# Optimization experiments

Hardware: AMD Instinct MI355X
Metric: run time of the kernel (lower is better)

The kernel has to match this reference:

```python
"""Hybrid chunk-causal streaming-encoder block (DEPTH layers, here 1).
Per layer: RMSNorm -> one combined input projection whose columns are partitioned between
an RWKV-7 time-mixing branch (16 heads x 64) and an S5 diagonal complex state-space branch
(32 channel groups x 16 channels, 64-dim complex state per group), plus a SiLU gate path for
each branch and a per-channel sigmoid merge gate for each branch. Each branch output is
projected to D_MODEL, the two are merged by their sigmoid gates, one output projection,
residual add. A final RMSNorm closes the trunk.
Input x: (BATCH, SEQ, D_MODEL) float32. Output: (BATCH, SEQ, D_MODEL).
All mixing is causal per frame (token shift, forward recurrences), hence chunk-causal.
"""
import math
import jax, jax.numpy as jnp
from jax import lax


D_MODEL = 1024
BATCH = 4
SEQ = 8192
DEPTH = 1

CHUNK = 64
RWKV_HEADS = 16
RWKV_HEAD_DIM = 64
RWKV_WIDTH = RWKV_HEADS * RWKV_HEAD_DIM
DECAY_LORA = 64
ICLR_LORA = 64
S5_GROUPS = 32
S5_GROUP_DIM = 16
S5_WIDTH = S5_GROUPS * S5_GROUP_DIM
S5_STATE = 64
SHIFT_WIDTH = 3 * RWKV_WIDTH + DECAY_LORA + ICLR_LORA
IN_WIDTH = SHIFT_WIDTH + RWKV_WIDTH + 2 * S5_WIDTH + 2 * D_MODEL
SPLIT_POINTS = (SHIFT_WIDTH,
                SHIFT_WIDTH + RWKV_WIDTH,
                SHIFT_WIDTH + RWKV_WIDTH + S5_WIDTH,
                SHIFT_WIDTH + RWKV_WIDTH + 2 * S5_WIDTH,
                SHIFT_WIDTH + RWKV_WIDTH + 2 * S5_WIDTH + D_MODEL)
RWKV_SPLITS = (RWKV_WIDTH, 2 * RWKV_WIDTH, 3 * RWKV_WIDTH, 3 * RWKV_WIDTH + DECAY_LORA)
RMS_EPS = 1e-6
LNX_EPS = 64e-5
DT_MIN = 1e-3
DT_MAX = 1e-1


def rms_norm(x, g):
    xf = x.astype(jnp.float32)
    y = xf * lax.rsqrt(jnp.mean(xf * xf, axis=-1, keepdims=True) + RMS_EPS)
    return (y * g.astype(jnp.float32)).astype(x.dtype)


def token_shift(z):
    return jnp.pad(z, ((0, 0), (1, 0), (0, 0)))[:, :-1]


def wkv7(r, w, k, v, a, b):
    bsz, seq, nh, nd = r.shape
    n_chunks = seq // CHUNK

    def to_chunks(t):
        return jnp.moveaxis(t, 1, 0).reshape(n_chunks, CHUNK, bsz, nh, nd)

    def frame_step(S, inp):
        r_t, w_t, k_t, v_t, a_t, b_t = inp
        sa = jnp.einsum('bhij,bhj->bhi', S, a_t)
        S = S * w_t[:, :, None, :] + sa[..., None] * b_t[:, :, None, :] + v_t[..., None] * k_t[:, :, None, :]
        return S, jnp.einsum('bhij,bhj->bhi', S, r_t)

    def chunk_step(S, inp):
        return lax.scan(frame_step, S, inp)

    S0 = jnp.zeros((bsz, nh, nd, nd), jnp.float32)
    _, y = lax.scan(chunk_step, S0, (to_chunks(r), to_chunks(w), to_chunks(k),
                                      to_chunks(v), to_chunks(a), to_chunks(b)))
    return jnp.moveaxis(y.reshape(seq, bsz, nh, nd), 0, 1)


def s5_scan(u, lam_re, lam_im, log_dt, b_re, b_im, c_re, c_im, d_skip):
    f32 = jnp.float32
    lam_re = lam_re.astype(f32)
    lam_im = lam_im.astype(f32)
    dt = jnp.exp(log_dt.astype(f32))[:, None]
    mag = jnp.exp(lam_re * dt)
    ang = lam_im * dt
    ab_re = mag * jnp.cos(ang)
    ab_im = mag * jnp.sin(ang)
    den = lam_re * lam_re + lam_im * lam_im
    nr = ab_re - 1.0
    f_re = (nr * lam_re + ab_im * lam_im) / den
    f_im = (ab_im * lam_re - nr * lam_im) / den
    b_re = b_re.astype(f32)
    b_im = b_im.astype(f32)
    bb_re = f_re[..., None] * b_re - f_im[..., None] * b_im
    bb_im = f_re[..., None] * b_im + f_im[..., None] * b_re
    u_t = jnp.moveaxis(u, 1, 0)
    bu_re = jnp.einsum('lbgh,gph->lbgp', u_t, bb_re)
    bu_im = jnp.einsum('lbgh,gph->lbgp', u_t, bb_im)
    seq = u_t.shape[0]
    a_re = jnp.broadcast_to(ab_re, (seq, 1) + ab_re.shape)
    a_im = jnp.broadcast_to(ab_im, (seq, 1) + ab_im.shape)

    def combine(e1, e2):
        a1r, a1i, b1r, b1i = e1
        a2r, a2i, b2r, b2i = e2
        return (a2r * a1r - a2i * a1i,
                a2r * a1i + a2i * a1r,
                a2r * b1r - a2i * b1i + b2r,
                a2r * b1i + a2i * b1r + b2i)

    _, _, s_re, s_im = lax.associative_scan(combine, (a_re, a_im, bu_re, bu_im), axis=0)
    y = (jnp.einsum('lbgp,ghp->blgh', s_re, c_re.astype(f32))
         - jnp.einsum('lbgp,ghp->blgh', s_im, c_im.astype(f32)))
    return y + d_skip.astype(f32) * u


def setup_inputs(seed: int = 0) -> dict:
    key = jax.random.key(seed)
    ks = jax.random.split(key, 32)
    f32 = jnp.float32
    L = DEPTH

    def nrm(k, shape, scale):
        return scale * jax.random.normal(k, shape, f32)

    x = jax.random.normal(ks[0], (BATCH, SEQ, D_MODEL), f32)
    norm_g = 1.0 + nrm(ks[1], (L, D_MODEL), 0.02)
    w_in = nrm(ks[2], (L, D_MODEL, IN_WIDTH), D_MODEL ** -0.5)
    mu_shift = jax.random.uniform(ks[3], (L, SHIFT_WIDTH), f32, 0.1, 0.9)
    ratio = jnp.arange(RWKV_WIDTH, dtype=f32) / (RWKV_WIDTH - 1)
    w0 = (-7.0 + 5.0 * ratio ** 0.85 + 0.5)[None, :] + nrm(ks[4], (L, RWKV_WIDTH), 0.1)
    w_up = nrm(ks[5], (L, DECAY_LORA, RWKV_WIDTH), 0.5 * DECAY_LORA ** -0.5)
    a0 = nrm(ks[6], (L, RWKV_WIDTH), 0.1)
    a_up = nrm(ks[7], (L, ICLR_LORA, RWKV_WIDTH), 0.5 * ICLR_LORA ** -0.5)
    k_k = 0.85 + nrm(ks[8], (L, RWKV_WIDTH), 0.02)
    k_a = 1.0 + nrm(ks[9], (L, RWKV_WIDTH), 0.02)
    r_k = nrm(ks[10], (L, RWKV_HEADS, RWKV_HEAD_DIM), 0.1)
    lnx_g = 1.0 + nrm(ks[11], (L, RWKV_WIDTH), 0.02)
    lnx_b = nrm(ks[12], (L, RWKV_WIDTH), 0.02)
    n_idx = jnp.arange(S5_STATE, dtype=f32)
    lam_re = -0.5 + nrm(ks[13], (L, S5_GROUPS, S5_STATE), 0.01)
    lam_im = math.pi * n_idx[None, None, :] + nrm(ks[14], (L, S5_GROUPS, S5_STATE), 0.01)
    log_dt = jax.random.uniform(ks[15], (L, S5_GROUPS), f32, math.log(DT_MIN), math.log(DT_MAX))
    b_re = nrm(ks[16], (L, S5_GROUPS, S5_STATE, S5_GROUP_DIM), (2 * S5_GROUP_DIM) ** -0.5)
    b_im = nrm(ks[17], (L, S5_GROUPS, S5_STATE, S5_GROUP_DIM), (2 * S5_GROUP_DIM) ** -0.5)
    c_re = nrm(ks[18], (L, S5_GROUPS, S5_GROUP_DIM, S5_STATE), S5_STATE ** -0.5)
    c_im = nrm(ks[19], (L, S5_GROUPS, S5_GROUP_DIM, S5_STATE), S5_STATE ** -0.5)
    d_skip = nrm(ks[20], (L, S5_GROUPS, S5_GROUP_DIM), 0.5)
    w_glu = nrm(ks[21], (L, S5_WIDTH, 2 * S5_WIDTH), S5_WIDTH ** -0.5)
    b_glu = nrm(ks[22], (L, 2 * S5_WIDTH), 0.02)
    p_a = nrm(ks[23], (L, RWKV_WIDTH, D_MODEL), RWKV_WIDTH ** -0.5)
    p_b = nrm(ks[24], (L, S5_WIDTH, D_MODEL), S5_WIDTH ** -0.5)
    w_out = nrm(ks[25], (L, D_MODEL, D_MODEL), D_MODEL ** -0.5)
    final_g = 1.0 + nrm(ks[26], (D_MODEL,), 0.02)
    return {'x': x, 'norm_g': norm_g, 'w_in': w_in, 'mu_shift': mu_shift, 'w0': w0,
            'w_up': w_up, 'a0': a0, 'a_up': a_up, 'k_k': k_k, 'k_a': k_a, 'r_k': r_k,
            'lnx_g': lnx_g, 'lnx_b': lnx_b, 'lam_re': lam_re, 'lam_im': lam_im,
            'log_dt': log_dt, 'b_re': b_re, 'b_im': b_im, 'c_re': c_re, 'c_im': c_im,
            'd_skip': d_skip, 'w_glu': w_glu, 'b_glu': b_glu, 'p_a': p_a, 'p_b': p_b,
            'w_out': w_out, 'final_g': final_g}


def reference(x, norm_g, w_in, mu_shift, w0, w_up, a0, a_up, k_k, k_a, r_k, lnx_g, lnx_b,
              lam_re, lam_im, log_dt, b_re, b_im, c_re, c_im, d_skip, w_glu, b_glu,
              p_a, p_b, w_out, final_g):
    f32 = jnp.float32
    bsz, seq, _ = x.shape
    H, N = RWKV_HEADS, RWKV_HEAD_DIM

    def heads(t):
        return t.reshape(bsz, seq, H, N).astype(f32)

    for l in range(DEPTH):
        h = rms_norm(x, norm_g[l])
        z = h @ w_in[l]
        zs, gate_a, u, gate_b, m_a, m_b = jnp.split(z, SPLIT_POINTS, axis=-1)

        zs = zs + mu_shift[l] * (token_shift(zs) - zs)
        r, k, v, xw, xa = jnp.split(zs, RWKV_SPLITS, axis=-1)
        w_log = -jax.nn.softplus(-(w0[l] + jnp.tanh(xw) @ w_up[l]).astype(f32)) - 0.5
        decay = jnp.exp(-jnp.exp(w_log))
        iclr = jax.nn.sigmoid((a0[l] + xa @ a_up[l]).astype(f32))
        iclr_h = iclr.reshape(bsz, seq, H, N)
        kk = heads(k * k_k[l])
        kk = kk / jnp.maximum(jnp.sqrt(jnp.sum(kk * kk, axis=-1, keepdims=True)), 1e-12)
        ka = k_a[l].reshape(H, N).astype(f32)
        k_h = heads(k) * (1.0 + (iclr_h - 1.0) * ka)
        r_h = heads(r)
        v_h = heads(v)
        y = wkv7(r_h, decay.reshape(bsz, seq, H, N), k_h, v_h, -kk, kk * iclr_h)
        mu = jnp.mean(y, axis=-1, keepdims=True)
        var = jnp.mean(jnp.square(y - mu), axis=-1, keepdims=True)
        y = (y - mu) * lax.rsqrt(var + LNX_EPS)
        y = y * lnx_g[l].reshape(H, N).astype(f32) + lnx_b[l].reshape(H, N).astype(f32)
        y = y + jnp.sum(r_h * k_h * r_k[l].astype(f32), axis=-1, keepdims=True) * v_h
        y_a = y.reshape(bsz, seq, RWKV_WIDTH).astype(x.dtype) * jax.nn.silu(gate_a)

        ys = s5_scan(u.reshape(bsz, seq, S5_GROUPS, S5_GROUP_DIM).astype(f32),
                     lam_re[l], lam_im[l], log_dt[l], b_re[l], b_im[l], c_re[l], c_im[l], d_skip[l])
        ys = jax.nn.gelu(ys.reshape(bsz, seq, S5_WIDTH).astype(x.dtype))
        g1, g2 = jnp.split(ys @ w_glu[l] + b_glu[l], 2, axis=-1)
        y_b = g1 * jax.nn.sigmoid(g2) * jax.nn.silu(gate_b)

        merged = jax.nn.sigmoid(m_a) * (y_a @ p_a[l]) + jax.nn.sigmoid(m_b) * (y_b @ p_b[l])
        x = x + merged @ w_out[l]
    return rms_norm(x, final_g)
```

## Files before the change

kernel.hip:

```cpp
#include <hip/hip_runtime.h>
#include <hip/hip_cooperative_groups.h>
#include <cstdio>
#include <cstdint>
namespace cg = cooperative_groups;

#ifndef MK_MULTI
#define MK_MULTI 0
#endif

#define LAS __attribute__((address_space(3)))
typedef unsigned short bf16_t;
typedef short bf16x8 __attribute__((ext_vector_type(8)));
typedef float f32x4 __attribute__((ext_vector_type(4)));
typedef float f32x2 __attribute__((ext_vector_type(2)));
typedef unsigned u32x4 __attribute__((ext_vector_type(4)));
typedef unsigned u32x2 __attribute__((ext_vector_type(2)));

constexpr int DM = 1024, NBATCH = 4, SEQ = 8192, NTOK = NBATCH * SEQ;
constexpr int INW = 7296, INWP = 7424;
constexpr size_t MiB = (size_t)1 << 20;
constexpr size_t WS_ZR = 1 * MiB, WS_ZK = 65 * MiB, WS_ZV = 129 * MiB, WS_ZGA = 193 * MiB, WS_ZU = 257 * MiB, WS_ZGB = 289 * MiB,
                 WS_ZMA = 321 * MiB, WS_ZMB = 385 * MiB, WS_ZX = 449 * MiB;
constexpr size_t WS_WIN = 465 * MiB, WS_WGLU = 480 * MiB, WS_WPA = 481 * MiB, WS_WPB = 483 * MiB, WS_WOUT = 484 * MiB, WS_WUP = 486 * MiB,
                 WS_AUP = 486 * MiB + 256 * 1024, WS_RK = 487 * MiB, WS_SLOC = 489 * MiB, WS_SSTART = 491 * MiB, WS_S5C = 493 * MiB, WS_END = 494 * MiB;
constexpr size_t S5_AB = 0, S5_APOW = 16384, S5_BBRE = 32768, S5_BBIM = 32768 + 131072, S5_CMT = 32768 + 262144  ;
constexpr size_t WS_IC = WS_ZU;
constexpr size_t WS_EE = WS_ZMB;
constexpr size_t WS_INVN = WS_SLOC;
constexpr size_t WS_YA = WS_ZR;
constexpr size_t WS_OB = WS_ZV;
constexpr size_t WS_MERGED = WS_ZK;
constexpr size_t OUT_YSG = 0, OUT_YB = 32 * MiB, OUT_MB = 64 * MiB;
constexpr int LDS_BYTES = 131072 + 32;
constexpr int NPHASE = 12;

struct Params { const float* in[27]; float* out; unsigned char* ws; int ph_lo, ph_hi; };

__device__ __forceinline__ unsigned pk2bf(float lo, float hi) { unsigned r; asm volatile("v_cvt_pk_bf16_f32 %0, %1, %2" : "=v"(r) : "v"(lo), "v"(hi)); return r; }
__device__ __forceinline__ bf16_t f2bf(float f) { return (bf16_t)(pk2bf(f, 0.f) & 0xffffu); }
__device__ __forceinline__ float bf2f(bf16_t v) { return __uint_as_float(((unsigned)v) << 16); }
__device__ __forceinline__ float bflo(unsigned w) { return __uint_as_float(w << 16); }
__device__ __forceinline__ float bfhi(unsigned w) { return __uint_as_float(w & 0xffff0000u); }
#define UNPACK8(v, f) do { (f)[0] = bflo((v).x); (f)[1] = bfhi((v).x); (f)[2] = bflo((v).y); (f)[3] = bfhi((v).y); (f)[4] = bflo((v).z); (f)[5] = bfhi((v).z); (f)[6] = bflo((v).w); (f)[7] = bfhi((v).w); } while (0)
__device__ __forceinline__ float fsigmoid(float x) { return __builtin_amdgcn_rcpf(1.0f + __expf(-x)); }
__device__ __forceinline__ float ftanh(float x) { const float t = __expf(2.0f * x); return 1.0f - 2.0f * __builtin_amdgcn_rcpf(t + 1.0f); }
__device__ __forceinline__ float fgelu_tanh(float x) { return 0.5f * x * (1.0f + ftanh(0.7978845608028654f * (x + 0.044715f * x * x * x))); }
template <int CTRL> __device__ __forceinline__ float dppf(float v) { return __int_as_float(__builtin_amdgcn_update_dpp(0, __float_as_int(v), CTRL, 0xf, 0xf, true)); }
__device__ __forceinline__ float allred16(float p) { p += dppf<0xB1>(p); p += dppf<0x4E>(p); p += dppf<0x124>(p); p += dppf<0x128>(p); return p; }
__device__ __forceinline__ float allred4(float p) { p += dppf<0xB1>(p); p += dppf<0x4E>(p); return p; }
__device__ __forceinline__ float allred64(float p) { p = allred16(p); p += __shfl_xor(p, 16); p += __shfl_xor(p, 32); return p; }
__device__ __forceinline__ void wave_lds_sync() { asm volatile("s_waitcnt lgkmcnt(0)" ::: "memory"); __builtin_amdgcn_wave_barrier(); asm volatile("" ::: "memory"); }

namespace pg8 {
constexpr int BM = 256, BK = 64, HALF = 128, HTB = HALF * BK * 2, STAGE_BYTES = 8 * HTB, NXCD = 8, WGM = 8;
__host__ __device__ __forceinline__ int lds_byte(int r, int c) { const int st = (r >> 4) * 2 + (c >> 5), rr = r & 15, cc = c & 31, ob = rr * 64 + cc * 2; return st * 1024 + (ob ^ (((ob >> 9) & 1) << 5)); }
__host__ __device__ __forceinline__ void stage_rc(int b, int& R, int& C) { const int st = b / 1024, sb = b % 1024, swz = sb ^ (((sb >> 9) & 1) << 5); R = (st >> 1) * 16 + swz / 64; C = (st & 1) * 32 + (swz % 64) / 2; }
__host__ __device__ __forceinline__ int perm32(int rho) { const int n = rho >> 4, i = rho & 15; return 8 * (i >> 2) + 4 * n + (i & 3); }
struct Unit { int pm, pn; };
struct Gemm { const bf16_t* A; const bf16_t* Bt; int M, N, K; };
struct StaticOrder {
    int nM, nN, nwg, G, c;
    __host__ __device__ void init(int M, int N, int G_, int c_) { nM = M / BM; nN = N / BM; nwg = nM * nN; G = G_; c = c_; }
    __host__ __device__ bool next(int i, Unit& u) const {
        const long L = (long)i * G + c; if (L >= nwg) return false;
        int wgid = (int)L; { const int q = nwg / NXCD, r = nwg % NXCD, xcd = wgid % NXCD, off = wgid / NXCD; wgid = (xcd < r ? xcd * (q + 1) : r * (q + 1) + (xcd - r) * q) + off; }
        const int nig = WGM * nN, gid = wgid / nig, fm = gid * WGM, gsz = (nM - fm) < WGM ? (nM - fm) : WGM;
        u.pm = fm + ((wgid % nig) % gsz); u.pn = (wgid % nig) / gsz; return true;
    }
};

template <class Epi>
__device__ __forceinline__ void gemm_phase(LAS unsigned char* lds, const Gemm g, const StaticOrder& S, const Epi& E) {
    const int tid = threadIdx.x, wid = __builtin_amdgcn_readfirstlane(tid >> 6), lane = tid & 63, wr = wid >> 2, wc = wid & 3, fr = lane & 15, fq = lane >> 4;
    const int K = g.K, nt = K / BK;
    unsigned voffA[2], voffB[2];
#pragma unroll
    for (int i = 0; i < 2; ++i) { int R, C; stage_rc(tid * 16 + i * 8192, R, C); const int Rb = Epi::PERM ? ((R & ~31) + perm32(R & 31)) : R;
        voffA[i] = (unsigned)(R * K + C) * 2u; voffB[i] = (unsigned)(Rb * K + C) * 2u; }
    const size_t kstep = (size_t)(BK * 2);
    const size_t hstep = (size_t)HALF * K * 2;
    const size_t tstep = 2 * hstep;
    const unsigned ldsw = (unsigned)wid * 1024u;
    const int aoff = lds_byte(wr * 64 + fr, fq * 8), boff = lds_byte(wc * 32 + fr, fq * 8);
#define PG8_SA(b, h) (((b) * 2 + (h)) * HTB)
#define PG8_SB(b, h) ((4 + (b) * 2 + (h)) * HTB)
#define PG8_STAGE(bufoff, gbase, voff) do { _Pragma("unroll") for (int _i = 0; _i < 2; ++_i) \
        __builtin_amdgcn_global_load_lds((const unsigned*)((const char*)(gbase) + (voff)[_i]), (LAS unsigned*)(lds + (bufoff) + ldsw + _i * 8192), 16, 0, 0); } while (0)
#define PG8_LDA(dst, b, h) do { _Pragma("unroll") for (int m = 0; m < 4; ++m) _Pragma("unroll") for (int k = 0; k < 2; ++k) dst[m][k] = *(const LAS bf16x8*)(lds + PG8_SA(b, h) + aoff + m * 2048 + k * 1024); } while (0)
#define PG8_LDB(dst, b, h) do { _Pragma("unroll") for (int n = 0; n < 2; ++n) _Pragma("unroll") for (int k = 0; k < 2; ++k) dst[n][k] = *(const LAS bf16x8*)(lds + PG8_SB(b, h) + boff + n * 2048 + k * 1024); } while (0)
#define PG8_MMA(ai, bj, At, Bt) do { __builtin_amdgcn_s_setprio(1); _Pragma("unroll") for (int m = 0; m < 4; ++m) _Pragma("unroll") for (int n = 0; n < 2; ++n) _Pragma("unroll") for (int k = 0; k < 2; ++k) \
        acc[ai][bj][m][n] = __builtin_amdgcn_mfma_f32_16x16x32_bf16(Bt[n][k], At[m][k], acc[ai][bj][m][n], 0, 0, 0); __builtin_amdgcn_s_setprio(0); } while (0)
#define PG8_WAIT_V(n) asm volatile("s_waitcnt vmcnt(" #n ")" ::: "memory")
#define PG8_WAIT_L(n) asm volatile("s_waitcnt lgkmcnt(" #n ")" ::: "memory")
#define PG8_BAR __builtin_amdgcn_s_barrier()
#define PG8_SCHED __builtin_amdgcn_sched_barrier(0)
    Unit cur, nxt; int ui = 0;
    if (!S.next(0, cur)) return;
    f32x4 acc[2][2][4][2];
#pragma unroll
    for (int a = 0; a < 2; ++a)
#pragma unroll
        for (int b = 0; b < 2; ++b)
#pragma unroll
            for (int m = 0; m < 4; ++m)
#pragma unroll
                for (int n = 0; n < 2; ++n) acc[a][b][m][n] = (f32x4){0.f, 0.f, 0.f, 0.f};
    bf16x8 At[4][2], B0[2][2], B1[2][2];
    const char* cA = (const char*)g.A + (size_t)cur.pm * tstep; const char* cB = (const char*)g.Bt + (size_t)cur.pn * tstep;
    PG8_STAGE(PG8_SB(0, 0), cB, voffB); PG8_STAGE(PG8_SA(0, 0), cA, voffA); PG8_STAGE(PG8_SB(0, 1), cB + hstep, voffB); PG8_STAGE(PG8_SA(0, 1), cA + hstep, voffA);
    if (wr == 1) PG8_BAR;
    PG8_WAIT_V(4); PG8_BAR;
    PG8_STAGE(PG8_SB(1, 0), cB + kstep, voffB); PG8_STAGE(PG8_SA(1, 0), cA + kstep, voffA); PG8_STAGE(PG8_SB(1, 1), cB + hstep + kstep, voffB);
    PG8_WAIT_V(6); PG8_BAR;
    for (;;) {
        const bool has_next = S.next(ui + 1, nxt);
        const char* nA = has_next ? (const char*)g.A + (size_t)nxt.pm * tstep : cA; const char* nB = has_next ? (const char*)g.Bt + (size_t)nxt.pn * tstep : cB;
        for (int t = 0; t < nt; t += 2) {
            const bool last = (t == nt - 2);
            const char* a1 = cA + (size_t)(t + 1) * kstep;
            const char* a2 = last ? nA : cA + (size_t)(t + 2) * kstep; const char* b2 = last ? nB : cB + (size_t)(t + 2) * kstep;
            const char* a3 = a2 + kstep; const char* b3 = b2 + kstep;
            PG8_LDB(B0, 0, 0); PG8_SCHED; PG8_LDA(At, 0, 0); PG8_STAGE(PG8_SA(1, 1), a1 + hstep, voffA);
            PG8_WAIT_L(8); PG8_BAR; PG8_WAIT_L(0); PG8_MMA(0, 0, At, B0); PG8_BAR; PG8_SCHED;
            PG8_LDB(B1, 0, 1); PG8_STAGE(PG8_SB(0, 0), b2, voffB);
            PG8_BAR; PG8_WAIT_L(0); PG8_MMA(0, 1, At, B1); PG8_BAR;
            PG8_LDA(At, 0, 1); PG8_STAGE(PG8_SA(0, 0), a2, voffA);
            PG8_BAR; PG8_WAIT_L(0); PG8_MMA(1, 0, At, B0); PG8_BAR; PG8_SCHED;
            PG8_STAGE(PG8_SB(0, 1), b2 + hstep, voffB);
            PG8_WAIT_V(6); PG8_BAR; PG8_MMA(1, 1, At, B1); PG8_BAR;
            PG8_LDB(B0, 1, 0); PG8_SCHED; PG8_LDA(At, 1, 0); PG8_STAGE(PG8_SA(0, 1), a2 + hstep, voffA);
            PG8_WAIT_L(8); PG8_BAR; PG8_WAIT_L(0); PG8_MMA(0, 0, At, B0); PG8_BAR; PG8_SCHED;
            PG8_LDB(B1, 1, 1); PG8_STAGE(PG8_SB(1, 0), b3, voffB);
            PG8_BAR; PG8_WAIT_L(0); PG8_MMA(0, 1, At, B1); PG8_BAR;
            PG8_LDA(At, 1, 1); PG8_STAGE(PG8_SA(1, 0), a3, voffA);
            PG8_BAR; PG8_WAIT_L(0); PG8_MMA(1, 0, At, B0); PG8_BAR; PG8_SCHED;
            PG8_STAGE(PG8_SB(1, 1), b3 + hstep, voffB);
            PG8_WAIT_V(6); PG8_BAR; PG8_MMA(1, 1, At, B1); PG8_BAR;
        }
        E(acc, cur, wr, wc, fr, fq);
        if (!has_next) break;
#pragma unroll
        for (int a = 0; a < 2; ++a)
#pragma unroll
            for (int b = 0; b < 2; ++b)
#pragma unroll
                for (int m = 0; m < 4; ++m)
#pragma unroll
                    for (int n = 0; n < 2; ++n) acc[a][b][m][n] = (f32x4){0.f, 0.f, 0.f, 0.f};
        cur = nxt; cA = nA; cB = nB; ++ui;
    }
    PG8_WAIT_V(0);
    if (wr == 0) PG8_BAR;
    PG8_BAR;
#undef PG8_SA
#undef PG8_SB
#undef PG8_STAGE
#undef PG8_LDA
#undef PG8_LDB
#undef PG8_MMA
#undef PG8_WAIT_V
#undef PG8_WAIT_L
#undef PG8_BAR
#undef PG8_SCHED
}
}

typedef f32x4 AccT[2][2][4][2];
struct EpiZ {
    static constexpr bool PERM = true;
    unsigned char* ws;
    __device__ __forceinline__ void operator()(const AccT& acc, const pg8::Unit& u, int wr, int wc, int fr, int fq) const {
        const int pn = u.pn; size_t base; int ld, c0;
        if (pn < 16) { base = WS_ZR + (size_t)(pn >> 2) * (64 * MiB); ld = 1024; c0 = (pn & 3) * 256; }
        else if (pn < 18) { base = WS_ZU; ld = 512; c0 = (pn - 16) * 256; }
        else if (pn < 20) { base = WS_ZGB; ld = 512; c0 = (pn - 18) * 256; }
        else if (pn < 24) { base = WS_ZMA; ld = 1024; c0 = (pn - 20) * 256; }
        else if (pn < 28) { base = WS_ZMB; ld = 1024; c0 = (pn - 24) * 256; }
        else { base = WS_ZX; ld = 256; c0 = 0; }
        bf16_t* O = (bf16_t*)(ws + base);
        const int row0 = u.pm * 256 + wr * 64 + fr, col0 = c0 + wc * 32 + 8 * fq;
#pragma unroll
        for (int ai = 0; ai < 2; ++ai)
#pragma unroll
            for (int m = 0; m < 4; ++m) { bf16_t* rowp = O + (size_t)(row0 + ai * 128 + m * 16) * ld + col0;
#pragma unroll
                for (int bj = 0; bj < 2; ++bj) { const f32x4 v0 = acc[ai][bj][m][0], v1 = acc[ai][bj][m][1];
                    u32x4 w; w.x = pk2bf(v0[0], v0[1]); w.y = pk2bf(v0[2], v0[3]); w.z = pk2bf(v1[0], v1[1]); w.w = pk2bf(v1[2], v1[3]);
                    *(u32x4*)(rowp + bj * 128) = w; } }
    }
};
struct EpiGlu {
    static constexpr bool PERM = true;
    unsigned char* ws; const float* bglu; bf16_t* yb;
    __device__ __forceinline__ void operator()(const AccT& acc, const pg8::Unit& u, int wr, int wc, int fr, int fq) const {
        const int j0 = u.pn * 128 + wc * 32 + 8 * fq; const int row0 = u.pm * 256 + wr * 64 + fr;
        const bf16_t* zgb = (const bf16_t*)(ws + WS_ZGB);
        u32x4 gvv[2][4];
#pragma unroll
        for (int ai = 0; ai < 2; ++ai)
#pragma unroll
            for (int m = 0; m < 4; ++m) gvv[ai][m] = *(const u32x4*)(zgb + (size_t)(row0 + ai * 128 + m * 16) * 512 + j0);
        const f32x4 b1a = *(const f32x4*)(bglu + j0), b1b = *(const f32x4*)(bglu + j0 + 4), b2a = *(const f32x4*)(bglu + 512 + j0), b2b = *(const f32x4*)(bglu + 512 + j0 + 4);
#pragma unroll
        for (int ai = 0; ai < 2; ++ai)
#pragma unroll
            for (int m = 0; m < 4; ++m) { const size_t row = (size_t)(row0 + ai * 128 + m * 16);
                float gt[8]; UNPACK8(gvv[ai][m], gt);
                float o[8];
#pragma unroll
                for (int e = 0; e < 8; ++e) { const float g1 = acc[ai][0][m][e >> 2][e & 3] + ((e < 4) ? b1a[e & 3] : b1b[e & 3]);
                    const float g2 = acc[ai][1][m][e >> 2][e & 3] + ((e < 4) ? b2a[e & 3] : b2b[e & 3]);
                    o[e] = g1 * fsigmoid(g2) * gt[e] * fsigmoid(gt[e]); }
                u32x4 w; w.x = pk2bf(o[0], o[1]); w.y = pk2bf(o[2], o[3]); w.z = pk2bf(o[4], o[5]); w.w = pk2bf(o[6], o[7]);
                *(u32x4*)(yb + row * 512 + j0) = w; }
    }
};
template <int MODE> struct EpiGate {
    static constexpr bool PERM = true;
    const bf16_t* gate; const bf16_t* addend; bf16_t* O;
    __device__ __forceinline__ void operator()(const AccT& acc, const pg8::Unit& u, int wr, int wc, int fr, int fq) const {
        const int row0 = u.pm * 256 + wr * 64 + fr, col0 = u.pn * 256 + wc * 32 + 8 * fq;
#pragma unroll
        for (int ai = 0; ai < 2; ++ai) {
            u32x4 gvv[4][2], avv[4][2];
#pragma unroll
            for (int m = 0; m < 4; ++m)
#pragma unroll
                for (int bj = 0; bj < 2; ++bj) { const size_t ro = (size_t)(row0 + ai * 128 + m * 16) * 1024 + col0 + bj * 128;
                    gvv[m][bj] = *(const u32x4*)(gate + ro); if (MODE == 1) avv[m][bj] = *(const u32x4*)(addend + ro); }
#pragma unroll
            for (int m = 0; m < 4; ++m)
// ... 91 lines not shown
        else if ((j -= 128) < 256) { const int nt = j >> 4, kt = j & 15; W = p.in[25]; ldw = 1024; k0 = kt * 64; Wt = (bf16_t*)(ws + WS_WOUT); ldt = 1024; drow0 = nt * 64; scol0 = nt * 64; }
        else { j -= 256; const int nt = j & 15; W = (j < 16) ? p.in[5] : p.in[7]; ldw = 1024; k0 = 0; Wt = (bf16_t*)(ws + ((j < 16) ? WS_WUP : WS_AUP)); ldt = 64; drow0 = nt * 64; scol0 = nt * 64; }
        transpose_tile(W, ldw, scol0, k0, Wt, ldt, drow0, zero, tile, tid);
    }
    {
        const float* x = p.in[0]; const float* gn = p.in[1]; bf16_t* hb = (bf16_t*)p.out;
        f32x4 gv[4];
#pragma unroll
        for (int i = 0; i < 4; ++i) gv[i] = *(const f32x4*)(gn + i * 256 + lane * 4);
        for (int row = bid * 8 + wave; row < NTOK; row += G * 8) {
            f32x4 v[4]; float ss = 0.f;
#pragma unroll
            for (int i = 0; i < 4; ++i) { v[i] = *(const f32x4*)(x + (size_t)row * 1024 + i * 256 + lane * 4); ss += v[i][0] * v[i][0] + v[i][1] * v[i][1] + v[i][2] * v[i][2] + v[i][3] * v[i][3]; }
            ss = allred64(ss);
            const float rs = rsqrtf(ss * (1.0f / 1024.0f) + 1e-6f);
#pragma unroll
            for (int i = 0; i < 4; ++i) { u32x2 o; o.x = pk2bf(v[i][0] * rs * gv[i][0], v[i][1] * rs * gv[i][1]); o.y = pk2bf(v[i][2] * rs * gv[i][2], v[i][3] * rs * gv[i][3]);
                *(u32x2*)(hb + (size_t)row * 1024 + i * 256 + lane * 4) = o; }
        }
    }
    {
        const int idx = bid * 512 + tid;
        if (idx < 2048) {
            const int g = idx >> 6, pp = idx & 63;
            const double dt = exp((double)p.in[15][g]); const double lr = (double)p.in[13][idx], li = (double)p.in[14][idx];
            const double mag = exp(lr * dt); double sn, cs; sincos_d(li * dt, sn, cs);
            const double abr = mag * cs, abi = mag * sn;
            const double den = lr * lr + li * li, nr = abr - 1.0;
            const double fre = (nr * lr + abi * li) / den, fim = (abi * lr - nr * li) / den;
            ((f32x2*)(ws + WS_S5C + S5_AB))[idx] = (f32x2){(float)abr, (float)abi};
            const double mag2 = exp(lr * dt * 256.0); double sn2, cs2; sincos_d(li * dt * 256.0, sn2, cs2);
            ((f32x2*)(ws + WS_S5C + S5_APOW))[idx] = (f32x2){(float)(mag2 * cs2), (float)(mag2 * sn2)};
            bf16_t* bbt = (bf16_t*)(ws + WS_S5C + S5_BBRE);
            for (int h = 0; h < 16; ++h) { const double br = (double)p.in[16][idx * 16 + h], bi = (double)p.in[17][idx * 16 + h];
                bbt[(size_t)(g * 128 + pp) * 16 + h] = f2bf((float)(fre * br - fim * bi)); bbt[(size_t)(g * 128 + 64 + pp) * 16 + h] = f2bf((float)(fre * bi + fim * br)); }
            bf16_t* cmt = (bf16_t*)(ws + WS_S5C + S5_CMT);
            for (int h = 0; h < 16; ++h) { cmt[(g * 16 + h) * 128 + 2 * pp] = f2bf(p.in[18][(g * 16 + h) * 64 + pp]); cmt[(g * 16 + h) * 128 + 2 * pp + 1] = f2bf(-p.in[19][(g * 16 + h) * 64 + pp]); }
        }
    }
}

__device__ __forceinline__ void shift8(const u32x4& cv, const u32x4& pv, const f32x4& m0, const f32x4& m1, bool first, float* o) {
    float c[8], pr[8]; UNPACK8(cv, c); UNPACK8(pv, pr);
#pragma unroll
    for (int e = 0; e < 8; ++e) { const float pe = first ? 0.f : pr[e]; const float m = (e < 4) ? m0[e & 3] : m1[e & 3]; o[e] = c[e] + m * (pe - c[e]); }
}
struct PrRaw { u32x4 rc[2], rp[2], kc[2], kp[2]; };
__device__ __forceinline__ void pr_load(PrRaw& q, const bf16_t* zr, const bf16_t* zk, size_t g, size_t gp, int h, int fq) {
#pragma unroll
    for (int ks = 0; ks < 2; ++ks) { const int cb = ks * 32 + fq * 8;
        q.rc[ks] = *(const u32x4*)(zr + g * 1024 + h * 64 + cb); q.rp[ks] = *(const u32x4*)(zr + gp * 1024 + h * 64 + cb);
        q.kc[ks] = *(const u32x4*)(zk + g * 1024 + h * 64 + cb); q.kp[ks] = *(const u32x4*)(zk + gp * 1024 + h * 64 + cb); }
}
constexpr int PR_KS = 0, PR_RS = 4352, PR_IC = 8704, PR_EE = 11008, PR_WAVE = 13312;
__device__ void phase_prep(const Params& p, unsigned char* ldsg) {
    const int tid = threadIdx.x, lane = tid & 63, wave = __builtin_amdgcn_readfirstlane(tid >> 6), fr = lane & 15, fq = lane >> 4;
    LAS unsigned char* sc = (LAS unsigned char*)ldsg + wave * PR_WAVE;
    unsigned char* ws = p.ws;
    const bf16_t* zr = (const bf16_t*)(ws + WS_ZR); const bf16_t* zk = (const bf16_t*)(ws + WS_ZK); const bf16_t* zx = (const bf16_t*)(ws + WS_ZX);
    const bf16_t* wupT = (const bf16_t*)(ws + WS_WUP); const bf16_t* aupT = (const bf16_t*)(ws + WS_AUP);
    bf16_t* ICg = (bf16_t*)(ws + WS_IC); bf16_t* EEg = (bf16_t*)(ws + WS_EE); float* INV = (float*)(ws + WS_INVN); float* RK = (float*)(ws + WS_RK);
    const float* mu = p.in[3];
    const int nw = gridDim.x * 8;
    for (int tb = blockIdx.x * 8 + wave; tb < NTOK / 16; tb += nw) {
        const size_t g0 = (size_t)tb * 16, g = g0 + fr; const bool first = ((g & (size_t)(SEQ - 1)) == 0); const size_t gp = first ? g : g - 1;
        bf16x8 Aw[2], Aa[2];
#pragma unroll
        for (int ks = 0; ks < 2; ++ks) {
            const int cb = ks * 32 + fq * 8; float o[8];
            { const u32x4 cv = *(const u32x4*)(zx + g * 256 + cb), pv = *(const u32x4*)(zx + gp * 256 + cb);
              shift8(cv, pv, *(const f32x4*)(mu + 3072 + cb), *(const f32x4*)(mu + 3072 + cb + 4), first, o);
              u32x4 w; w.x = pk2bf(ftanh(o[0]), ftanh(o[1])); w.y = pk2bf(ftanh(o[2]), ftanh(o[3])); w.z = pk2bf(ftanh(o[4]), ftanh(o[5])); w.w = pk2bf(ftanh(o[6]), ftanh(o[7])); Aw[ks] = __builtin_bit_cast(bf16x8, w); }
            { const u32x4 cv = *(const u32x4*)(zx + g * 256 + 64 + cb), pv = *(const u32x4*)(zx + gp * 256 + 64 + cb);
              shift8(cv, pv, *(const f32x4*)(mu + 3136 + cb), *(const f32x4*)(mu + 3136 + cb + 4), first, o);
              u32x4 w; w.x = pk2bf(o[0], o[1]); w.y = pk2bf(o[2], o[3]); w.z = pk2bf(o[4], o[5]); w.w = pk2bf(o[6], o[7]); Aa[ks] = __builtin_bit_cast(bf16x8, w); }
        }
        PrRaw q; pr_load(q, zr, zk, g, gp, 0, fq);
      for (int h = 0; h < 16; ++h) {
        const PrRaw c = q;
        if (h + 1 < 16) pr_load(q, zr, zk, g, gp, h + 1, fq);
#pragma unroll
        for (int ks = 0; ks < 2; ++ks) {
            const int cb = ks * 32 + fq * 8; float o[8];
            { shift8(c.rc[ks], c.rp[ks], *(const f32x4*)(mu + h * 64 + cb), *(const f32x4*)(mu + h * 64 + cb + 4), first, o);
              *(LAS f32x4*)(sc + PR_RS + fr * 272 + cb * 4) = (f32x4){o[0], o[1], o[2], o[3]}; *(LAS f32x4*)(sc + PR_RS + fr * 272 + cb * 4 + 16) = (f32x4){o[4], o[5], o[6], o[7]}; }
            { shift8(c.kc[ks], c.kp[ks], *(const f32x4*)(mu + 1024 + h * 64 + cb), *(const f32x4*)(mu + 1024 + h * 64 + cb + 4), first, o);
              *(LAS f32x4*)(sc + PR_KS + fr * 272 + cb * 4) = (f32x4){o[0], o[1], o[2], o[3]}; *(LAS f32x4*)(sc + PR_KS + fr * 272 + cb * 4 + 16) = (f32x4){o[4], o[5], o[6], o[7]}; }
        }
        wave_lds_sync();
        float ss[4] = {0.f, 0.f, 0.f, 0.f}, rk[4] = {0.f, 0.f, 0.f, 0.f};
#pragma unroll
        for (int nt = 0; nt < 4; ++nt) {
            f32x4 lw = (f32x4){0.f, 0.f, 0.f, 0.f}, la = (f32x4){0.f, 0.f, 0.f, 0.f};
#pragma unroll
            for (int ks = 0; ks < 2; ++ks) {
                const bf16x8 bw = *(const bf16x8*)(wupT + (size_t)(h * 64 + nt * 16 + fr) * 64 + ks * 32 + fq * 8);
                const bf16x8 ba = *(const bf16x8*)(aupT + (size_t)(h * 64 + nt * 16 + fr) * 64 + ks * 32 + fq * 8);
                lw = __builtin_amdgcn_mfma_f32_16x16x32_bf16(Aw[ks], bw, lw, 0, 0, 0);
                la = __builtin_amdgcn_mfma_f32_16x16x32_bf16(Aa[ks], ba, la, 0, 0, 0);
            }
            const int c = nt * 16 + fr, cc = h * 64 + c;
            const float w0c = p.in[4][cc], a0c = p.in[6][cc], kkc = p.in[8][cc], kac = p.in[9][cc], rkc = p.in[10][cc];
#pragma unroll
            for (int j = 0; j < 4; ++j) {
                const int tok = fq * 4 + j;
                const float kraw = *(const LAS float*)(sc + PR_KS + tok * 272 + c * 4), rr = *(const LAS float*)(sc + PR_RS + tok * 272 + c * 4);
                const float ee = 0.6065306597126334f * fsigmoid(w0c + lw[j]);
                const float ic = fsigmoid(a0c + la[j]);
                const float kk = kraw * kkc, kh = kraw * (1.0f + (ic - 1.0f) * kac);
                ss[j] += kk * kk; rk[j] += rr * kh * rkc;
                *(LAS bf16_t*)(sc + PR_IC + tok * 144 + c * 2) = f2bf(ic); *(LAS bf16_t*)(sc + PR_EE + tok * 144 + c * 2) = f2bf(ee);
            }
        }
#pragma unroll
        for (int j = 0; j < 4; ++j) { ss[j] = allred16(ss[j]); rk[j] = allred16(rk[j]); }
        if (fr == 0) {
#pragma unroll
            for (int j = 0; j < 4; ++j) { const size_t gi = (g0 + fq * 4 + j) * 16 + h; INV[gi] = 1.0f / fmaxf(sqrtf(ss[j]), 1e-12f); RK[gi] = rk[j]; }
        }
        wave_lds_sync();
#pragma unroll
        for (int i = 0; i < 2; ++i) { const int piece = lane + i * 64, row = piece >> 3, c8 = (piece & 7) * 8;
            *(u32x4*)(ICg + (g0 + row) * 1024 + h * 64 + c8) = *(const LAS u32x4*)(sc + PR_IC + row * 144 + c8 * 2);
            *(u32x4*)(EEg + (g0 + row) * 1024 + h * 64 + c8) = *(const LAS u32x4*)(sc + PR_EE + row * 144 + c8 * 2); }
        wave_lds_sync();
      }
    }
// ... 359 lines not shown
        unsigned* bar = b.bar;
        __builtin_amdgcn_s_waitcnt(0);
        unsigned nloc = b.st[0], nx = b.st[1];
        if (nloc == 0u) { xcd_barrier_complete(bar, b.x, nloc, nx); b.st[0] = nloc; b.st[1] = nx; }
        const unsigned old = xb_add(&bar[XB_XSUB(b.x)], 1u);
        const unsigned gen = old / nloc;
        if (old + 1u == (gen + 1u) * nloc) {
            __builtin_amdgcn_fence(__ATOMIC_RELEASE, "agent");
            asm volatile("s_waitcnt vmcnt(0)" ::: "memory");
            const unsigned og = xb_add(&bar[XB_TOP], 1u);
            const unsigned tg = og / nx;
            if (og + 1u == (tg + 1u) * nx) xb_add(&bar[XB_TOPGEN], 1u);
            else XB_SPIN(xb_ld(&bar[XB_TOPGEN]) == tg, bar);
            __builtin_amdgcn_fence(__ATOMIC_ACQUIRE, "agent");
            xb_add(&bar[XB_XGEN(b.x)], 1u);
            asm volatile("s_waitcnt vmcnt(0)" ::: "memory");
        } else {
            XB_SPIN(xb_ld(&bar[XB_XGEN(b.x)]) == gen, bar);
            __builtin_amdgcn_fence(__ATOMIC_ACQUIRE, "agent");
            asm volatile("s_waitcnt vmcnt(0)" ::: "memory");
        }
    }
    __syncthreads();
}

__global__ void __launch_bounds__(512, 2) mega_fwd(Params p) {
    extern __shared__ __attribute__((aligned(16))) unsigned char lds[];
    unsigned char* ws = p.ws;
    volatile LAS unsigned* xst = (volatile LAS unsigned*)((LAS unsigned char*)lds + 131072);
    if (threadIdx.x < 8) xst[threadIdx.x] = 0u;
    __syncthreads();
    XcdBarrier xbar = xcd_barrier_post((unsigned*)ws, xst);
#ifndef PHASE_MASK
#define PHASE_MASK 0xfff
#endif
#define PH_ON(n) ((PHASE_MASK >> (n)) & 1)
#ifndef REPEAT_MASK
#define REPEAT_MASK 0
#endif
#define PH_BEGIN(n) if (PH_ON(n) && p.ph_lo <= (n) && (n) < p.ph_hi) { for (int _r = 0; _r <= ((REPEAT_MASK >> (n)) & 1); ++_r) {
#define PH_END(n) } if ((n) + 1 < p.ph_hi) { xcd_barrier(xbar); } }
    unsigned char* ob = (unsigned char*)p.out;
    if (p.ph_lo < 0) cg::this_grid().sync();
    PH_BEGIN(0) phase_prologue(p, lds); PH_END(0)
    int vb = (int)blockIdx.x;
    if (p.ph_hi - p.ph_lo > 1) {
        if (threadIdx.x == 0) { unsigned okc = ((gridDim.x & 7u) == 0u) ? 1u : 0u;
            for (unsigned j = 0; j < 16; ++j) { const unsigned cnt = xb_ld((unsigned*)ws + XB_XCNT(j)); if (cnt != ((j < 8) ? gridDim.x / 8u : 0u)) okc = 0u; }
            xst[1 + 4] = okc; }
        __syncthreads();
        if (xst[5] != 0u) vb = (int)(xst[2] * 8u + xst[3]);
        __syncthreads();
    }
    PH_BEGIN(1) { pg8::StaticOrder S; pg8::Gemm g{(const bf16_t*)p.out, (const bf16_t*)(ws + WS_WIN), NTOK, INWP, 1024}; S.init(g.M, g.N, (int)gridDim.x, vb);
                  EpiZ E{ws}; pg8::gemm_phase((LAS unsigned char*)lds, g, S, E); } PH_END(1)
    PH_BEGIN(2) phase_s5<false>(p, lds); PH_END(2)
    PH_BEGIN(3) phase_s5<true>(p, lds); PH_END(3)
    PH_BEGIN(4) { pg8::StaticOrder S; pg8::Gemm g{(const bf16_t*)(ob + OUT_YSG), (const bf16_t*)(ws + WS_WGLU), NTOK, 1024, 512}; S.init(g.M, g.N, (int)gridDim.x, vb);
                  EpiGlu E{ws, p.in[22], (bf16_t*)(ob + OUT_YB)}; pg8::gemm_phase((LAS unsigned char*)lds, g, S, E); } PH_END(4)
    PH_BEGIN(5) { pg8::StaticOrder S; pg8::Gemm g{(const bf16_t*)(ob + OUT_YB), (const bf16_t*)(ws + WS_WPB), NTOK, 1024, 512}; S.init(g.M, g.N, (int)gridDim.x, vb);
                  EpiGate<0> E{(const bf16_t*)(ws + WS_ZMB), nullptr, (bf16_t*)(ob + OUT_MB)}; pg8::gemm_phase((LAS unsigned char*)lds, g, S, E); } PH_END(5)
    PH_BEGIN(6) phase_prep(p, lds); PH_END(6)
    PH_BEGIN(7) phase_wkv(p, lds, vb); PH_END(7)
    PH_BEGIN(8) phase_ya(p); PH_END(8)
    PH_BEGIN(9) { pg8::StaticOrder S; pg8::Gemm g{(const bf16_t*)(ws + WS_YA), (const bf16_t*)(ws + WS_WPA), NTOK, 1024, 1024}; S.init(g.M, g.N, (int)gridDim.x, vb);
                  EpiGate<1> E{(const bf16_t*)(ws + WS_ZMA), (const bf16_t*)(ob + OUT_MB), (bf16_t*)(ws + WS_MERGED)}; pg8::gemm_phase((LAS unsigned char*)lds, g, S, E); } PH_END(9)
    PH_BEGIN(10) { pg8::StaticOrder S; pg8::Gemm g{(const bf16_t*)(ws + WS_MERGED), (const bf16_t*)(ws + WS_WOUT), NTOK, 1024, 1024}; S.init(g.M, g.N, (int)gridDim.x, vb);
                  EpiOut E{(bf16_t*)(ws + WS_OB)}; pg8::gemm_phase((LAS unsigned char*)lds, g, S, E); } PH_END(10)
#ifdef EXTRA_SYNCS
    for (int _e = 0; _e < EXTRA_SYNCS; ++_e) cg::this_grid().sync();
#endif
    PH_BEGIN(11) phase_final_norm(p); PH_END(11)
}

extern "C" void kernel_launch(void* const* d_in, const int* in_sizes, int n_in, void* d_out, int out_size, void* d_ws, size_t ws_size, hipStream_t stream) {
    static int grid = 0;
    if (grid == 0) {
        if (n_in != 27 || out_size != NTOK * DM || ws_size < WS_END) { fprintf(stderr, "kernel_launch: unexpected sizes (n_in %d out %d ws %zu, need %zu)\n", n_in, out_size, ws_size, (size_t)WS_END); grid = -1; return; }
        int dev = 0, cus = 0, per_cu = 0;
        (void)hipGetDevice(&dev); (void)hipDeviceGetAttribute(&cus, hipDeviceAttributeMultiprocessorCount, dev);
        if (hipFuncSetAttribute((const void*)mega_fwd, hipFuncAttributeMaxDynamicSharedMemorySize, LDS_BYTES) != hipSuccess) { fprintf(stderr, "kernel_launch: hipFuncSetAttribute failed\n"); grid = -1; return; }
        if (hipOccupancyMaxActiveBlocksPerMultiprocessor(&per_cu, (const void*)mega_fwd, 512, LDS_BYTES) != hipSuccess || per_cu < 1) { fprintf(stderr, "kernel_launch: occupancy query says %d blocks/CU\n", per_cu); per_cu = 1; }
        (void)hipGetLastError();
        grid = cus > 0 ? cus : 256;
    }
    if (grid < 0) return;
    if (hipMemsetAsync(d_ws, 0, XCD_BAR_WORDS * 4, stream) != hipSuccess) { fprintf(stderr, "kernel_launch: memset failed\n"); return; }
    Params p{};
    for (int i = 0; i < 27; ++i) p.in[i] = (const float*)d_in[i];
    p.out = (float*)d_out; p.ws = (unsigned char*)d_ws;
#if MK_MULTI
    for (int ph = 0; ph < NPHASE; ++ph) { p.ph_lo = ph; p.ph_hi = ph + 1; hipLaunchKernelGGL(mega_fwd, dim3(grid), dim3(512), LDS_BYTES, stream, p); }
#else
    p.ph_lo = 0; p.ph_hi = NPHASE;
    void* args[] = {&p};
    hipError_t e = hipLaunchCooperativeKernel((const void*)mega_fwd, dim3(grid), dim3(512), args, LDS_BYTES, stream);
    if (e != hipSuccess) fprintf(stderr, "kernel_launch: cooperative launch failed: %s (grid %d)\n", hipGetErrorString(e), grid);
#endif
}
```

Before: 1.847 ms.

## Split-K the tail column tile of the input projection GEMM

The input projection GEMM has a final 256-column tile (the token-shift x columns) that is now computed as two split-K halves of 8 k-tiles each. The halves are scheduled as extra units after the main tiles, and each writes to its own workspace buffer (ZX, plus a new ZX2). The prep phase reads both buffers and sums the partial results before applying the token shift. The aim is to shorten the tail of the persistent GEMM schedule by giving the last tiles half the work. This costs an extra 16 MiB of workspace plus extra reads in prep.

```diff
diff --git a/kernel.hip b/kernel.hip
--- a/kernel.hip
+++ b/kernel.hip
@@ -22,7 +22,7 @@
 constexpr size_t WS_ZR = 1 * MiB, WS_ZK = 65 * MiB, WS_ZV = 129 * MiB, WS_ZGA = 193 * MiB, WS_ZU = 257 * MiB, WS_ZGB = 289 * MiB,
                  WS_ZMA = 321 * MiB, WS_ZMB = 385 * MiB, WS_ZX = 449 * MiB;
 constexpr size_t WS_WIN = 465 * MiB, WS_WGLU = 480 * MiB, WS_WPA = 481 * MiB, WS_WPB = 483 * MiB, WS_WOUT = 484 * MiB, WS_WUP = 486 * MiB,
-                 WS_AUP = 486 * MiB + 256 * 1024, WS_RK = 487 * MiB, WS_SLOC = 489 * MiB, WS_SSTART = 491 * MiB, WS_S5C = 493 * MiB, WS_END = 494 * MiB;
+                 WS_AUP = 486 * MiB + 256 * 1024, WS_RK = 487 * MiB, WS_SLOC = 489 * MiB, WS_SSTART = 491 * MiB, WS_S5C = 493 * MiB, WS_ZX2 = 494 * MiB  , WS_END = 510 * MiB;
 constexpr size_t S5_AB = 0, S5_APOW = 16384, S5_BBRE = 32768, S5_BBIM = 32768 + 131072, S5_CMT = 32768 + 262144  ;
 constexpr size_t WS_IC = WS_ZU;
 constexpr size_t WS_EE = WS_ZMB;
@@ -56,16 +56,20 @@
 __host__ __device__ __forceinline__ int lds_byte(int r, int c) { const int st = (r >> 4) * 2 + (c >> 5), rr = r & 15, cc = c & 31, ob = rr * 64 + cc * 2; return st * 1024 + (ob ^ (((ob >> 9) & 1) << 5)); }
 __host__ __device__ __forceinline__ void stage_rc(int b, int& R, int& C) { const int st = b / 1024, sb = b % 1024, swz = sb ^ (((sb >> 9) & 1) << 5); R = (st >> 1) * 16 + swz / 64; C = (st & 1) * 32 + (swz % 64) / 2; }
 __host__ __device__ __forceinline__ int perm32(int rho) { const int n = rho >> 4, i = rho & 15; return 8 * (i >> 2) + 4 * n + (i & 3); }
-struct Unit { int pm, pn; };
+struct Unit { int pm, pn, kt0, nt; };
 struct Gemm { const bf16_t* A; const bf16_t* Bt; int M, N, K; };
 struct StaticOrder {
-    int nM, nN, nwg, G, c;
-    __host__ __device__ void init(int M, int N, int G_, int c_) { nM = M / BM; nN = N / BM; nwg = nM * nN; G = G_; c = c_; }
+    int nM, nN, nwg, G, c, tailN, tailNt;
+    __host__ __device__ void init(int M, int N, int G_, int c_) { nM = M / BM; nN = N / BM; nwg = nM * nN; G = G_; c = c_; tailN = 0; tailNt = 0; }
     __host__ __device__ bool next(int i, Unit& u) const {
-        const long L = (long)i * G + c; if (L >= nwg) return false;
-        int wgid = (int)L; { const int q = nwg / NXCD, r = nwg % NXCD, xcd = wgid % NXCD, off = wgid / NXCD; wgid = (xcd < r ? xcd * (q + 1) : r * (q + 1) + (xcd - r) * q) + off; }
+        const int L = i * G + c;
+        if (L >= nwg + tailN) return false;
+        const bool tail = (L >= nwg); const int j = L - nwg;
+        int wgid = tail ? 0 : L; { const int q = nwg / NXCD, r = nwg % NXCD, xcd = wgid % NXCD, off = wgid / NXCD; wgid = (xcd < r ? xcd * (q + 1) : r * (q + 1) + (xcd - r) * q) + off; }
         const int nig = WGM * nN, gid = wgid / nig, fm = gid * WGM, gsz = (nM - fm) < WGM ? (nM - fm) : WGM;
-        u.pm = fm + ((wgid % nig) % gsz); u.pn = (wgid % nig) / gsz; return true;
+        const int pm_m = fm + ((wgid % nig) % gsz), pn_m = (wgid % nig) / gsz;
+        u.pm = tail ? (j >> 1) : pm_m; u.pn = tail ? nN : pn_m; u.kt0 = tail ? (j & 1) * tailNt : 0; u.nt = tail ? tailNt : 0;
+        return true;
     }
 };
 
@@ -106,7 +110,8 @@
 #pragma unroll
                 for (int n = 0; n < 2; ++n) acc[a][b][m][n] = (f32x4){0.f, 0.f, 0.f, 0.f};
     bf16x8 At[4][2], B0[2][2], B1[2][2];
-    const char* cA = (const char*)g.A + (size_t)cur.pm * tstep; const char* cB = (const char*)g.Bt + (size_t)cur.pn * tstep;
+    const char* cA = (const char*)g.A + (size_t)cur.pm * tstep + (size_t)cur.kt0 * kstep; const char* cB = (const char*)g.Bt + (size_t)cur.pn * tstep + (size_t)cur.kt0 * kstep;
+    int unt = cur.nt ? cur.nt : nt;
     PG8_STAGE(PG8_SB(0, 0), cB, voffB); PG8_STAGE(PG8_SA(0, 0), cA, voffA); PG8_STAGE(PG8_SB(0, 1), cB + hstep, voffB); PG8_STAGE(PG8_SA(0, 1), cA + hstep, voffA);
     if (wr == 1) PG8_BAR;
     PG8_WAIT_V(4); PG8_BAR;
@@ -114,9 +119,9 @@
     PG8_WAIT_V(6); PG8_BAR;
     for (;;) {
         const bool has_next = S.next(ui + 1, nxt);
-        const char* nA = has_next ? (const char*)g.A + (size_t)nxt.pm * tstep : cA; const char* nB = has_next ? (const char*)g.Bt + (size_t)nxt.pn * tstep : cB;
-        for (int t = 0; t < nt; t += 2) {
-            const bool last = (t == nt - 2);
+        const char* nA = has_next ? (const char*)g.A + (size_t)nxt.pm * tstep + (size_t)nxt.kt0 * kstep : cA; const char* nB = has_next ? (const char*)g.Bt + (size_t)nxt.pn * tstep + (size_t)nxt.kt0 * kstep : cB;
+        for (int t = 0; t < unt; t += 2) {
+            const bool last = (t == unt - 2);
             const char* a1 = cA + (size_t)(t + 1) * kstep;
             const char* a2 = last ? nA : cA + (size_t)(t + 2) * kstep; const char* b2 = last ? nB : cB + (size_t)(t + 2) * kstep;
             const char* a3 = a2 + kstep; const char* b3 = b2 + kstep;
@@ -147,7 +152,7 @@
                 for (int m = 0; m < 4; ++m)
 #pragma unroll
                     for (int n = 0; n < 2; ++n) acc[a][b][m][n] = (f32x4){0.f, 0.f, 0.f, 0.f};
-        cur = nxt; cA = nA; cB = nB; ++ui;
+        cur = nxt; cA = nA; cB = nB; unt = cur.nt ? cur.nt : nt; ++ui;
     }
     PG8_WAIT_V(0);
     if (wr == 0) PG8_BAR;
@@ -176,7 +181,7 @@
         else if (pn < 20) { base = WS_ZGB; ld = 512; c0 = (pn - 18) * 256; }
         else if (pn < 24) { base = WS_ZMA; ld = 1024; c0 = (pn - 20) * 256; }
         else if (pn < 28) { base = WS_ZMB; ld = 1024; c0 = (pn - 24) * 256; }
-        else { base = WS_ZX; ld = 256; c0 = 0; }
+        else { base = u.kt0 ? WS_ZX2 : WS_ZX; ld = 256; c0 = 0; }
         bf16_t* O = (bf16_t*)(ws + base);
         const int row0 = u.pm * 256 + wr * 64 + fr, col0 = c0 + wc * 32 + 8 * fq;
 #pragma unroll
@@ -374,12 +379,17 @@
         q.rc[ks] = *(const u32x4*)(zr + g * 1024 + h * 64 + cb); q.rp[ks] = *(const u32x4*)(zr + gp * 1024 + h * 64 + cb);
         q.kc[ks] = *(const u32x4*)(zk + g * 1024 + h * 64 + cb); q.kp[ks] = *(const u32x4*)(zk + gp * 1024 + h * 64 + cb); }
 }
+__device__ __forceinline__ void shift8s(const u32x4& c1, const u32x4& c2, const u32x4& p1, const u32x4& p2, const f32x4& m0, const f32x4& m1, bool first, float* o) {
+    float a[8], b[8], c[8], d[8]; UNPACK8(c1, a); UNPACK8(c2, b); UNPACK8(p1, c); UNPACK8(p2, d);
+#pragma unroll
+    for (int e = 0; e < 8; ++e) { const float cc = a[e] + b[e], pe = first ? 0.f : c[e] + d[e]; const float m = (e < 4) ? m0[e & 3] : m1[e & 3]; o[e] = cc + m * (pe - cc); }
+}
 constexpr int PR_KS = 0, PR_RS = 4352, PR_IC = 8704, PR_EE = 11008, PR_WAVE = 13312;
 __device__ void phase_prep(const Params& p, unsigned char* ldsg) {
     const int tid = threadIdx.x, lane = tid & 63, wave = __builtin_amdgcn_readfirstlane(tid >> 6), fr = lane & 15, fq = lane >> 4;
     LAS unsigned char* sc = (LAS unsigned char*)ldsg + wave * PR_WAVE;
     unsigned char* ws = p.ws;
-    const bf16_t* zr = (const bf16_t*)(ws + WS_ZR); const bf16_t* zk = (const bf16_t*)(ws + WS_ZK); const bf16_t* zx = (const bf16_t*)(ws + WS_ZX);
+    const bf16_t* zr = (const bf16_t*)(ws + WS_ZR); const bf16_t* zk = (const bf16_t*)(ws + WS_ZK); const bf16_t* zx = (const bf16_t*)(ws + WS_ZX); const bf16_t* zx2 = (const bf16_t*)(ws + WS_ZX2);
     const bf16_t* wupT = (const bf16_t*)(ws + WS_WUP); const bf16_t* aupT = (const bf16_t*)(ws + WS_AUP);
     bf16_t* ICg = (bf16_t*)(ws + WS_IC); bf16_t* EEg = (bf16_t*)(ws + WS_EE); float* INV = (float*)(ws + WS_INVN); float* RK = (float*)(ws + WS_RK);
     const float* mu = p.in[3];
@@ -390,11 +400,11 @@
 #pragma unroll
         for (int ks = 0; ks < 2; ++ks) {
             const int cb = ks * 32 + fq * 8; float o[8];
-            { const u32x4 cv = *(const u32x4*)(zx + g * 256 + cb), pv = *(const u32x4*)(zx + gp * 256 + cb);
-              shift8(cv, pv, *(const f32x4*)(mu + 3072 + cb), *(const f32x4*)(mu + 3072 + cb + 4), first, o);
+            { const u32x4 cv = *(const u32x4*)(zx + g * 256 + cb), pv = *(const u32x4*)(zx + gp * 256 + cb), cv2 = *(const u32x4*)(zx2 + g * 256 + cb), pv2 = *(const u32x4*)(zx2 + gp * 256 + cb);
+              shift8s(cv, cv2, pv, pv2, *(const f32x4*)(mu + 3072 + cb), *(const f32x4*)(mu + 3072 + cb + 4), first, o);
               u32x4 w; w.x = pk2bf(ftanh(o[0]), ftanh(o[1])); w.y = pk2bf(ftanh(o[2]), ftanh(o[3])); w.z = pk2bf(ftanh(o[4]), ftanh(o[5])); w.w = pk2bf(ftanh(o[6]), ftanh(o[7])); Aw[ks] = __builtin_bit_cast(bf16x8, w); }
-            { const u32x4 cv = *(const u32x4*)(zx + g * 256 + 64 + cb), pv = *(const u32x4*)(zx + gp * 256 + 64 + cb);
-              shift8(cv, pv, *(const f32x4*)(mu + 3136 + cb), *(const f32x4*)(mu + 3136 + cb + 4), first, o);
+            { const u32x4 cv = *(const u32x4*)(zx + g * 256 + 64 + cb), pv = *(const u32x4*)(zx + gp * 256 + 64 + cb), cv2 = *(const u32x4*)(zx2 + g * 256 + 64 + cb), pv2 = *(const u32x4*)(zx2 + gp * 256 + 64 + cb);
+              shift8s(cv, cv2, pv, pv2, *(const f32x4*)(mu + 3136 + cb), *(const f32x4*)(mu + 3136 + cb + 4), first, o);
               u32x4 w; w.x = pk2bf(o[0], o[1]); w.y = pk2bf(o[2], o[3]); w.z = pk2bf(o[4], o[5]); w.w = pk2bf(o[6], o[7]); Aa[ks] = __builtin_bit_cast(bf16x8, w); }
         }
         PrRaw q; pr_load(q, zr, zk, g, gp, 0, fq);
@@ -860,7 +870,7 @@
         if (xst[5] != 0u) vb = (int)(xst[2] * 8u + xst[3]);
         __syncthreads();
     }
-    PH_BEGIN(1) { pg8::StaticOrder S; pg8::Gemm g{(const bf16_t*)p.out, (const bf16_t*)(ws + WS_WIN), NTOK, INWP, 1024}; S.init(g.M, g.N, (int)gridDim.x, vb);
+    PH_BEGIN(1) { pg8::StaticOrder S; pg8::Gemm g{(const bf16_t*)p.out, (const bf16_t*)(ws + WS_WIN), NTOK, INWP, 1024}; S.init(g.M, 7168, (int)gridDim.x, vb); S.tailN = 2 * S.nM; S.tailNt = 8;
                   EpiZ E{ws}; pg8::gemm_phase((LAS unsigned char*)lds, g, S, E); } PH_END(1)
     PH_BEGIN(2) phase_s5<false>(p, lds); PH_END(2)
     PH_BEGIN(3) phase_s5<true>(p, lds); PH_END(3)
```

After: 1.834 ms. About the same (-0.7%).
